# Optimization experiments

Measured on AMD Instinct MI355X. Metric: run time of the kernel, lower is better.

## Reference

```python
import jax, jax.numpy as jnp
from jax import lax

D_MODEL = 1024
BATCH = 32
SEQ = 256
DEPTH = 2
DEC_BATCH = 2
DEC_SEQ = 2048
PAST_LEN = 512

GRID_W = 64
EPS = 1e-6
N_BRANCH = 3
D_RNN = 1024
LRU_HEADS = 8
LRU_BLOCK = D_RNN // LRU_HEADS
LRU_CONV_W = 4
LRU_C = 8.0
N_HEADS = 8
N_KV_HEADS = 2
KV_GROUPS = N_HEADS // N_KV_HEADS
HEAD_DIM = 128
D_ATTN = N_HEADS * HEAD_DIM
D_KV = N_KV_HEADS * HEAD_DIM
WINDOW = 128
BLOCK_Q = 128
ROPE_BASE = 10000.0
NEG_INF = -1e30
D_POOL = 1024
POOL_WINDOWS = (2, 4, 8, 16)
POOL_GROUP = D_POOL // len(POOL_WINDOWS)
D_IN = D_RNN + D_ATTN + 2 * D_KV + D_POOL + N_BRANCH * D_MODEL
D_FF = 2816
FFN_CONV_W = 3


def rmsnorm(x, g):
    xf = x.astype(jnp.float32)
    xf = xf * lax.rsqrt(jnp.mean(xf * xf, axis=-1, keepdims=True) + EPS)
    return xf.astype(x.dtype) * g


def dwconv(x, w, b, pad_left):
    T = x.shape[1]
    width = w.shape[0]
    xp = jnp.pad(x, ((0, 0), (pad_left, width - 1 - pad_left), (0, 0)))
    y = xp[:, 0:T] * w[0]
    for k in range(1, width):
        y = y + xp[:, k:k + T] * w[k]
    return y + b


def linear_scan(a, b, h0):
    b = b.at[:, 0].add(a[:, 0] * h0)

    def combine(left, right):
        a_l, b_l = left
        a_r, b_r = right
        return a_l * a_r, a_r * b_l + b_r

    _, h = lax.associative_scan(combine, (a, b), axis=1)
    return h


def rglru_direction(x, wa, ba, wx, bx, lam, h0):
    B, T, _ = x.shape
    xb = x.reshape(B, T, LRU_HEADS, LRU_BLOCK)
    r = jax.nn.sigmoid(jnp.einsum('bthi,hij->bthj', xb, wa).reshape(B, T, D_RNN) + ba)
    i = jax.nn.sigmoid(jnp.einsum('bthi,hij->bthj', xb, wx).reshape(B, T, D_RNN) + bx)
    log_a = -LRU_C * r * jax.nn.softplus(-lam)
    a = jnp.exp(log_a)
    b = jnp.sqrt(-jnp.expm1(2.0 * log_a)) * (i * x)
    return linear_scan(a, b, h0)


def rglru_bidir(x, p, h0):
    xf = x.astype(jnp.float32)
    h0 = h0.astype(jnp.float32)
    hf = rglru_direction(xf, p['lru_wa'][0], p['lru_ba'][0], p['lru_wx'][0], p['lru_bx'][0],
                         p['lru_lambda'][0], h0[:, 0])
    hb = jnp.flip(rglru_direction(jnp.flip(xf, 1), p['lru_wa'][1], p['lru_ba'][1], p['lru_wx'][1],
                                  p['lru_bx'][1], p['lru_lambda'][1], h0[:, 1]), 1)
    final = jnp.stack([hf[:, -1], hb[:, 0]], axis=1)
    return (hf + hb).astype(x.dtype), final.astype(x.dtype)


def rope_half(x, pos):
    nf = x.shape[-1] // 2
    freqs = ROPE_BASE ** (-jnp.arange(nf, dtype=jnp.float32) / nf)
    ang = pos.astype(jnp.float32)[:, None] * freqs[None, :]
    cos = jnp.cos(ang)[None, :, None, :]
    sin = jnp.sin(ang)[None, :, None, :]
    xf = x.astype(jnp.float32)
    x1, x2 = xf[..., :nf], xf[..., nf:]
    return jnp.concatenate([x1 * cos - x2 * sin, x1 * sin + x2 * cos], axis=-1)


def axial_rope(x):
    T = x.shape[1]
    rows = T // GRID_W
    row, col = jnp.meshgrid(jnp.arange(rows), jnp.arange(GRID_W), indexing='ij')
    half = x.shape[-1] // 2
    out = jnp.concatenate([rope_half(x[..., :half], row.reshape(-1)),
                           rope_half(x[..., half:], col.reshape(-1))], axis=-1)
    return out.astype(x.dtype)


def sink_logits(sink, B):
    return jnp.broadcast_to(sink.astype(jnp.float32).reshape(1, N_KV_HEADS, KV_GROUPS, 1, 1),
                            (B, N_KV_HEADS, KV_GROUPS, BLOCK_Q, 1))


def attn_context(q, k, v, sink):
    B, S = q.shape[:2]
    scale = HEAD_DIM ** -0.5
    sink_b = sink_logits(sink, B)

    def block(j):
        qj = lax.dynamic_slice_in_dim(q, j * BLOCK_Q, BLOCK_Q, axis=1)
        qj = qj.reshape(B, BLOCK_Q, N_KV_HEADS, KV_GROUPS, HEAD_DIM)
        s = jnp.einsum('bqkgd,bckd->bkgqc', qj, k).astype(jnp.float32) * scale
        pr = jax.nn.softmax(jnp.concatenate([s, sink_b], axis=-1), axis=-1)[..., :S]
        o = jnp.einsum('bkgqc,bckd->bqkgd', pr.astype(v.dtype), v)
        return o.reshape(B, BLOCK_Q, D_ATTN)

    out = lax.map(block, jnp.arange(S // BLOCK_Q))
    return jnp.transpose(out, (1, 0, 2, 3)).reshape(B, S, D_ATTN)


def attn_latent(q, k, v, kc, vc, sink):
    B, T = q.shape[:2]
    Lc = kc.shape[1]
    span = BLOCK_Q + 2 * WINDOW
    scale = HEAD_DIM ** -0.5
    kp = jnp.pad(k, ((0, 0), (WINDOW, WINDOW), (0, 0), (0, 0)))
    vp = jnp.pad(v, ((0, 0), (WINDOW, WINDOW), (0, 0), (0, 0)))
    sink_b = sink_logits(sink, B)

    def block(j):
        start = j * BLOCK_Q
        qj = lax.dynamic_slice_in_dim(q, start, BLOCK_Q, axis=1)
        qj = qj.reshape(B, BLOCK_Q, N_KV_HEADS, KV_GROUPS, HEAD_DIM)
        kj = lax.dynamic_slice_in_dim(kp, start, span, axis=1)
        vj = lax.dynamic_slice_in_dim(vp, start, span, axis=1)
        qpos = start + jnp.arange(BLOCK_Q)
        kpos = start - WINDOW + jnp.arange(span)
        valid = ((jnp.abs(qpos[:, None] - kpos[None, :]) <= WINDOW)
                 & (kpos >= 0)[None, :] & (kpos < T)[None, :])
        s_w = jnp.einsum('bqkgd,bwkd->bkgqw', qj, kj).astype(jnp.float32) * scale
        s_w = jnp.where(valid, s_w, NEG_INF)
        s_c = jnp.einsum('bqkgd,bckd->bkgqc', qj, kc).astype(jnp.float32) * scale
        pr = jax.nn.softmax(jnp.concatenate([s_w, s_c, sink_b], axis=-1), axis=-1)
        o = (jnp.einsum('bkgqw,bwkd->bqkgd', pr[..., :span].astype(vj.dtype), vj)
             + jnp.einsum('bkgqc,bckd->bqkgd', pr[..., span:span + Lc].astype(vc.dtype), vc))
        return o.reshape(B, BLOCK_Q, D_ATTN)

    out = lax.map(block, jnp.arange(T // BLOCK_Q))
    return jnp.transpose(out, (1, 0, 2, 3)).reshape(B, T, D_ATTN)


def multiscale_pool(x, w, scale):
    B, T, _ = x.shape
    xf = x.astype(jnp.float32)
    csum = jnp.concatenate([jnp.zeros((B, 1, D_POOL), jnp.float32), jnp.cumsum(xf, axis=1)], axis=1)
    t = jnp.arange(T)
    parts = []
    for gi, win in enumerate(POOL_WINDOWS):
        c0, c1 = gi * POOL_GROUP, (gi + 1) * POOL_GROUP
        lo = jnp.clip(t - win // 2, 0, T)
        hi = jnp.clip(t + win // 2, 0, T)
        cnt = (hi - lo).astype(jnp.float32)[None, :, None]
        mean = (csum[:, hi, c0:c1] - csum[:, lo, c0:c1]) / cnt
        parts.append(mean - xf[..., c0:c1])
    pooled = jnp.stack(parts, axis=2).astype(x.dtype)
    y = jnp.einsum('btgi,gij->btgj', pooled, w).reshape(B, T, D_POOL)
    return y * scale


def trunk_layer(x, mod, p, ctx_k, ctx_v, ctx_h):
    latent = ctx_k is not None
    B, T, _ = x.shape
    shift1, scale1, gate1, shift2, scale2, gate2 = jnp.split(mod, 6, axis=-1)
    h = rmsnorm(x, p['norm1']) * (1.0 + scale1) + shift1
    proj = h @ p['w_in']
    s0 = D_RNN
    s1 = s0 + D_ATTN
    s2 = s1 + D_KV
    s3 = s2 + D_KV
    s4 = s3 + D_POOL
    xa, q, k, v, xc, g = (proj[..., :s0], proj[..., s0:s1], proj[..., s1:s2],
                          proj[..., s2:s3], proj[..., s3:s4], proj[..., s4:])
    xa = dwconv(xa, p['lru_conv'], p['lru_conv_b'], LRU_CONV_W // 2)
    h0 = ctx_h if latent else jnp.zeros((B, 2, D_RNN), x.dtype)
    ya, h_final = rglru_bidir(xa, p, h0)
    q = q.reshape(B, T, N_HEADS, HEAD_DIM)
    k = k.reshape(B, T, N_KV_HEADS, HEAD_DIM)
    v = v.reshape(B, T, N_KV_HEADS, HEAD_DIM)
    if latent:
        yb = attn_latent(axial_rope(q), axial_rope(k), v, ctx_k, ctx_v, p['attn_sink'])
    else:
        yb = attn_context(q, k, v, p['attn_sink'])
    yc = multiscale_pool(xc, p['pool_w'], p['pool_scale'])
    gates = jax.nn.sigmoid(g + p['b_gate']).reshape(B, T, N_BRANCH, D_MODEL)
    merged = (gates[:, :, 0] * (ya @ p['w_branch'][0])
              + gates[:, :, 1] * (yb @ p['w_branch'][1])
              + gates[:, :, 2] * (yc @ p['w_branch'][2]))
    x = x + gate1 * (merged @ p['w_out'])
    h2 = rmsnorm(x, p['norm2']) * (1.0 + scale2) + shift2
    up = h2 @ p['ffn_up']
    gff = dwconv(up[..., :D_FF], p['ffn_conv'], p['ffn_conv_b'], FFN_CONV_W // 2)
    x = x + gate2 * ((jax.nn.gelu(gff) * up[..., D_FF:]) @ p['ffn_down'])
    return x, k, v, h_final


def setup_inputs(seed: int = 0) -> dict:
    key = jax.random.key(seed)
    ks = iter(jax.random.split(key, 32))

    def nrm(shape, s):
        return jax.random.normal(next(ks), shape, jnp.float32) * s

    u = jax.random.uniform(next(ks), (DEPTH, 2, D_RNN), jnp.float32, minval=0.9, maxval=0.999)
    a0 = u ** (1.0 / LRU_C)
    lru_lambda = jnp.log(a0) - jnp.log1p(-a0)
    return {
        'x_prompt': nrm((BATCH, SEQ, D_MODEL), 1.0),
        'x_sample': nrm((DEC_BATCH, DEC_SEQ, D_MODEL), 1.0),
        'cache_k': nrm((DEC_BATCH, DEPTH, PAST_LEN, N_KV_HEADS, HEAD_DIM), 1.0),
        'cache_v': nrm((DEC_BATCH, DEPTH, PAST_LEN, N_KV_HEADS, HEAD_DIM), 1.0),
        'state_lru': nrm((DEC_BATCH, DEPTH, 2, D_RNN), 0.5),
        'c': nrm((DEC_BATCH, D_MODEL), 1.0),
        'c_ctx': nrm((D_MODEL,), 1.0),
        'w_ada': nrm((DEPTH, D_MODEL, 6 * D_MODEL), 0.5 * D_MODEL ** -0.5),
        'b_ada': nrm((DEPTH, 6 * D_MODEL), 0.02),
        'norm1': 1.0 + nrm((DEPTH, D_MODEL), 0.05),
        'norm2': 1.0 + nrm((DEPTH, D_MODEL), 0.05),
        'w_in': nrm((DEPTH, D_MODEL, D_IN), D_MODEL ** -0.5),
        'b_gate': nrm((DEPTH, N_BRANCH * D_MODEL), 0.1),
        'lru_conv': nrm((DEPTH, LRU_CONV_W, D_RNN), LRU_CONV_W ** -0.5),
        'lru_conv_b': nrm((DEPTH, D_RNN), 0.02),
        'lru_wa': nrm((DEPTH, 2, LRU_HEADS, LRU_BLOCK, LRU_BLOCK), LRU_BLOCK ** -0.5),
        'lru_ba': nrm((DEPTH, 2, D_RNN), 0.1),
        'lru_wx': nrm((DEPTH, 2, LRU_HEADS, LRU_BLOCK, LRU_BLOCK), LRU_BLOCK ** -0.5),
        'lru_bx': nrm((DEPTH, 2, D_RNN), 0.1),
        'lru_lambda': lru_lambda,
        'attn_sink': nrm((DEPTH, N_HEADS), 0.5),
        'pool_w': nrm((DEPTH, len(POOL_WINDOWS), POOL_GROUP, POOL_GROUP), POOL_GROUP ** -0.5),
        'pool_scale': 1.0 + nrm((DEPTH, D_POOL), 0.05),
        'w_branch': nrm((DEPTH, N_BRANCH, D_MODEL, D_MODEL), D_MODEL ** -0.5),
        'w_out': nrm((DEPTH, D_MODEL, D_MODEL), D_MODEL ** -0.5),
        'ffn_up': nrm((DEPTH, D_MODEL, 2 * D_FF), D_MODEL ** -0.5),
        'ffn_conv': nrm((DEPTH, FFN_CONV_W, D_FF), FFN_CONV_W ** -0.5),
        'ffn_conv_b': nrm((DEPTH, D_FF), 0.02),
        'ffn_down': nrm((DEPTH, D_FF, D_MODEL), D_FF ** -0.5),
        'final_norm': 1.0 + nrm((D_MODEL,), 0.05),
    }


def reference(x_prompt, x_sample, cache_k, cache_v, state_lru, c, c_ctx, w_ada, b_ada, norm1, norm2,
              w_in, b_gate, lru_conv, lru_conv_b, lru_wa, lru_ba, lru_wx, lru_bx, lru_lambda, attn_sink,
# ... rest of the reference not shown
```

## Files before the change

### kernel.hip

```cpp
#include <hip/hip_runtime.h>
#include <hip/hip_cooperative_groups.h>
#include <cstdio>
namespace cg = cooperative_groups;

#define LAS __attribute__((address_space(3)))
typedef unsigned short bf16_t;
typedef short bf16x8 __attribute__((ext_vector_type(8)));
typedef float f32x4 __attribute__((ext_vector_type(4)));
typedef unsigned u32x4 __attribute__((ext_vector_type(4)));
typedef unsigned u32x2 __attribute__((ext_vector_type(2)));
typedef short bf16x4 __attribute__((ext_vector_type(4)));

constexpr int MROWS = 12288, MCTX = 8192;
constexpr size_t S24 = (size_t)MROWS * 1024 * 2;
constexpr size_t OFF_WIN = 0;
constexpr size_t OFF_WBR = OFF_WIN + (size_t)6656 * 1024 * 2;
constexpr size_t OFF_WOUT = OFF_WBR + (size_t)3 * 1024 * 1024 * 2;
constexpr size_t OFF_WUP = OFF_WOUT + (size_t)1024 * 1024 * 2;
constexpr size_t OFF_WDN = OFF_WUP + (size_t)5632 * 1024 * 2;
constexpr size_t OFF_GW = OFF_WDN + (size_t)1024 * 2816 * 2;
constexpr size_t OFF_PW = OFF_GW + (size_t)2 * 8 * 256 * 128 * 2;
constexpr size_t OFF_MOD = OFF_PW + (size_t)4 * 256 * 256 * 2;
constexpr size_t OFF_CK = OFF_MOD + (size_t)2 * 3 * 6144 * 4;
constexpr size_t OFF_CV = OFF_CK + (size_t)2 * 2 * 512 * 256 * 2;
constexpr size_t OFF_ROPE = OFF_CV + (size_t)2 * 2 * 512 * 256 * 2;
constexpr size_t OFF_SUMM = OFF_ROPE + (size_t)2 * 64 * 32 * 4;
constexpr size_t OFF_BAR = OFF_SUMM + (size_t)2 * 2 * 16 * 1024 * 2 * 4;
constexpr size_t OFF_ACT0 = OFF_BAR + 16384;
constexpr size_t OFF_XAQ = OFF_ACT0;
constexpr size_t OFF_XC = OFF_XAQ + 2 * S24;
constexpr size_t OFF_KB = OFF_XC + S24;
constexpr size_t OFF_VB = OFF_KB + (size_t)MROWS * 256 * 2;
constexpr size_t OFF_GT = OFF_VB + (size_t)MROWS * 256 * 2;
constexpr size_t OFF_YB = OFF_GT + S24;
constexpr size_t OFF_PL = OFF_YB + S24;
constexpr size_t OFF_YA = OFF_PL + S24;
constexpr size_t OFF_H = OFF_YA + S24;
constexpr size_t OFF_END = OFF_H + S24;
constexpr size_t OFF_U = OFF_XAQ;
constexpr size_t OFF_ACT = OFF_PL;
constexpr size_t OUT_K = (size_t)MROWS * 1024;
constexpr size_t OUT_V = OUT_K + (size_t)32 * 2 * 256 * 256;
constexpr size_t OUT_H = OUT_V + (size_t)32 * 2 * 256 * 256;

struct Params {
    const float *x_prompt, *x_sample, *cache_k, *cache_v, *state_lru, *c, *c_ctx, *w_ada, *b_ada, *norm1, *norm2,
        *w_in, *b_gate, *lru_conv, *lru_conv_b, *lru_wa, *lru_ba, *lru_wx, *lru_bx, *lru_lambda, *attn_sink,
        *pool_w, *pool_scale, *w_branch, *w_out, *ffn_up, *ffn_conv, *ffn_conv_b, *ffn_down, *final_norm;
    float* out; unsigned char* ws;
};

__device__ __forceinline__ unsigned short f2bf(float f) { unsigned u = __float_as_uint(f); u += 0x7FFFu + ((u >> 16) & 1u); return (unsigned short)(u >> 16); }
__device__ __forceinline__ float bf2f(unsigned short b) { return __uint_as_float(((unsigned)b) << 16); }
__device__ __forceinline__ unsigned pack2(float a, float b) { return (unsigned)f2bf(a) | ((unsigned)f2bf(b) << 16); }
__device__ __forceinline__ int otid() { int t = threadIdx.x; asm volatile("" : "+v"(t)); return t; }
__device__ __forceinline__ float sigmoidf_(float x) { return __builtin_amdgcn_rcpf(1.0f + __expf(-x)); }

constexpr int HTB = 128 * 64 * 2;
__device__ __forceinline__ int lds_byte(int r, int c) { const int st = (r >> 4) * 2 + (c >> 5), rr = r & 15, cc = c & 31, ob = rr * 64 + cc * 2; return st * 1024 + (ob ^ (((ob >> 9) & 1) << 5)); }
__device__ __forceinline__ void stage_rc(int b, int& R, int& C) { const int st = b / 1024, sb = b % 1024, swz = sb ^ (((sb >> 9) & 1) << 5); R = (st >> 1) * 16 + swz / 64; C = (st & 1) * 32 + (swz % 64) / 2; }

struct Unit { const char* a; const char* b; int pm, pn, z, row0, m192; };
struct Sched {
    const char* A; const char* B; int lda, ldb, acol, nM, nN, G, c, tm;
    __device__ __forceinline__ bool next(int i, Unit& u) const {
        const long L = (long)i * G + c; const int nwg = nM * nN; if (L >= nwg) return false;
        int wgid = (int)L; { const int q = nwg / 8, r = nwg % 8, xcd = wgid % 8, off = wgid / 8; wgid = (xcd < r ? xcd * (q + 1) : r * (q + 1) + (xcd - r) * q) + off; }
        const int nig = 8 * nN, gid = wgid / nig, fm = gid * 8, gsz = (nM - fm) < 8 ? (nM - fm) : 8;
        u.pm = fm + ((wgid % nig) % gsz); u.pn = (wgid % nig) / gsz;
        u.a = A + ((size_t)u.pm * tm * lda + (size_t)u.pn * acol) * 2; u.b = B + (size_t)u.pn * 256 * ldb * 2; u.z = 0; u.row0 = u.pm * tm; u.m192 = (tm == 192); return true;
    }
};
struct MergeSched {
    const char* ws; int lda, ldb, c;
    __device__ __forceinline__ bool next(int i, Unit& u) const {
        if (c >= 192 || i >= 6) return false;
        const int nN = 4;
        int wgid = c; { const int q = 24, xcd = wgid % 8, off = wgid / 8; wgid = xcd * q + off; }
        const int nig = 8 * nN, gid = wgid / nig, fm = gid * 8;
        u.pm = fm + ((wgid % nig) % 8); u.pn = (wgid % nig) / 8; u.z = i; u.row0 = u.pm * 256; u.m192 = 0;
        const int j = i >> 1;
        const size_t aoff = (size_t)u.row0 * 1024 * 2;
        size_t ao = OFF_H, bo = OFF_WIN + (size_t)3584 * 1024 * 2;
        if (i & 1) { bo = OFF_WBR; ao = OFF_YA; if (j == 1) ao = OFF_YB; if (j == 2) ao = OFF_XC; }
        u.a = ws + ao + aoff; u.b = ws + bo + ((size_t)j * 1024 + (size_t)u.pn * 256) * 1024 * 2;
        return true;
    }
};

template <class Epi, class SchedT, bool M192 = false>
__device__ __forceinline__ void gemm_phase(LAS unsigned char* lds, const SchedT& S, const int K_, const Epi& E) {
    int K = K_; asm volatile("" : "+s"(K));
    int tid_ = threadIdx.x; asm volatile("" : "+v"(tid_));
    const int tid = tid_, wid = __builtin_amdgcn_readfirstlane(tid >> 6), lane = tid & 63, wr = wid >> 2, wc = wid & 3, fr = lane & 15, fq = lane >> 4;
    const int nt = K / 64;
    unsigned voffA[2], voffB[2];
#pragma unroll
    for (int i = 0; i < 2; ++i) { int R, C; stage_rc(tid * 16 + i * 8192, R, C); voffA[i] = (unsigned)(R * S.lda + C) * 2u; voffB[i] = (unsigned)(R * S.ldb + C) * 2u; }
    const size_t kstep = 128;
    const size_t hstepA = (size_t)128 * S.lda * 2, hstepB = (size_t)128 * S.ldb * 2;
    const unsigned ldsw = (unsigned)wid * 1024u;
    const int aoff = lds_byte(wr * 64 + fr, fq * 8), boff = lds_byte(wc * 32 + fr, fq * 8);
#define G_SA(b, h) (((b) * 2 + (h)) * HTB)
#define G_SB(b, h) ((4 + (b) * 2 + (h)) * HTB)
#define G_STAGE(bufoff, gbase, voff) do { _Pragma("unroll") for (int _i = 0; _i < 2; ++_i) \
        __builtin_amdgcn_global_load_lds((const unsigned*)((const char*)(gbase) + (voff)[_i]), (LAS unsigned*)(lds + (bufoff) + ldsw + _i * 8192), 16, 0, 0); } while (0)
#define G_LDA(dst, b, h) do { _Pragma("unroll") for (int m = 0; m < 4; ++m) _Pragma("unroll") for (int k = 0; k < 2; ++k) dst[m][k] = *(const LAS bf16x8*)(lds + G_SA(b, h) + aoff + m * 2048 + k * 1024); } while (0)
#define G_LDB(dst, b, h) do { _Pragma("unroll") for (int n = 0; n < 2; ++n) _Pragma("unroll") for (int k = 0; k < 2; ++k) dst[n][k] = *(const LAS bf16x8*)(lds + G_SB(b, h) + boff + n * 2048 + k * 1024); } while (0)
#define G_MMA(ai, bj, At, Bt) do { if (M192 && (ai) == 1 && wr == 1) break; __builtin_amdgcn_s_setprio(1); _Pragma("unroll") for (int m = 0; m < 4; ++m) _Pragma("unroll") for (int n = 0; n < 2; ++n) _Pragma("unroll") for (int k = 0; k < 2; ++k) \
        acc[ai][bj][m][n] = __builtin_amdgcn_mfma_f32_16x16x32_bf16(Bt[n][k], At[m][k], acc[ai][bj][m][n], 0, 0, 0); __builtin_amdgcn_s_setprio(0); } while (0)
#define G_WAIT_V(n) asm volatile("s_waitcnt vmcnt(" #n ")" ::: "memory")
#define G_WAIT_L(n) asm volatile("s_waitcnt lgkmcnt(" #n ")" ::: "memory")
#define G_BAR __builtin_amdgcn_s_barrier()
#define G_SCHED __builtin_amdgcn_sched_barrier(0)
    Unit cur, nxt; int ui = 0;
    if (!S.next(0, cur)) return;
    f32x4 acc[2][2][4][2];
#pragma unroll
    for (int a = 0; a < 2; ++a)
#pragma unroll
        for (int b = 0; b < 2; ++b)
#pragma unroll
            for (int m = 0; m < 4; ++m)
#pragma unroll
                for (int n = 0; n < 2; ++n) acc[a][b][m][n] = (f32x4){0.f, 0.f, 0.f, 0.f};
    bf16x8 At[4][2], B0[2][2], B1[2][2];
    const char* cA = cur.a; const char* cB = cur.b;
    G_STAGE(G_SB(0, 0), cB, voffB); G_STAGE(G_SA(0, 0), cA, voffA); G_STAGE(G_SB(0, 1), cB + hstepB, voffB); G_STAGE(G_SA(0, 1), cA + hstepA, voffA);
    if (wr == 1) G_BAR;
    G_WAIT_V(4); G_BAR;
    G_STAGE(G_SB(1, 0), cB + kstep, voffB); G_STAGE(G_SA(1, 0), cA + kstep, voffA); G_STAGE(G_SB(1, 1), cB + hstepB + kstep, voffB);
    G_WAIT_V(6); G_BAR;
    for (;;) {
        const bool has_next = S.next(ui + 1, nxt);
        const char* nA = has_next ? nxt.a : cA; const char* nB = has_next ? nxt.b : cB;
        for (int t = 0; t < nt; t += 2) {
            const bool last = (t == nt - 2);
// ... 311 lines not shown
__device__ void final_norm_phase(float* X, const float* __restrict__ gw) {
    const int tid = otid(); const int lane = tid & 63, wv = blockIdx.x * 8 + (tid >> 6), nw = gridDim.x * 8;
    for (int row = wv; row < MROWS; row += nw) {
        f32x4 v[4]; float ss = 0.f;
#pragma unroll
        for (int i = 0; i < 4; ++i) { v[i] = *(const f32x4*)(X + (size_t)row * 1024 + i * 256 + lane * 4); ss += v[i][0] * v[i][0] + v[i][1] * v[i][1] + v[i][2] * v[i][2] + v[i][3] * v[i][3]; }
#pragma unroll
        for (int o = 32; o >= 1; o >>= 1) ss += __shfl_xor(ss, o);
        const float rstd = rsqrtf(ss * (1.0f / 1024.0f) + 1e-6f);
#pragma unroll
        for (int i = 0; i < 4; ++i) { const int col = i * 256 + lane * 4; const f32x4 g = *(const f32x4*)(gw + col);
            f32x4 h;
#pragma unroll
            for (int e = 0; e < 4; ++e) h[e] = v[i][e] * rstd * g[e];
            *(f32x4*)(X + (size_t)row * 1024 + col) = h; }
    }
}

__device__ void pool_phase(const bf16_t* __restrict__ XC, bf16_t* __restrict__ PL) {
    const int tid = otid();
    for (int idx = blockIdx.x * 512 + tid; idx < (MROWS / 16) * 128; idx += gridDim.x * 512) {
        const int rs = (idx >> 7) * 16, ch = (idx & 127) * 8, g = ch >> 8, half = 1 << g;
        const int T = rs < MCTX ? 256 : 2048, row0 = rs < MCTX ? (rs & ~255) : MCTX + ((rs - MCTX) & ~2047), tl0 = rs - row0;
        const bf16_t* base = XC + (size_t)row0 * 1024 + ch;
        float s[8];
#pragma unroll
        for (int e = 0; e < 8; ++e) s[e] = 0.f;
        { const int lo = max(tl0 - half, 0), hi = min(tl0 + half, T);
          for (int t = lo; t < hi; ++t) { const bf16x8 x = *(const bf16x8*)(base + (size_t)t * 1024);
#pragma unroll
              for (int e = 0; e < 8; ++e) s[e] += bf2f((unsigned short)x[e]); } }
#pragma unroll 4
        for (int i = 0; i < 16; ++i) {
            const int t = tl0 + i;
            const int lo = max(t - half, 0), hi = min(t + half, T);
            const bf16x8 xs = *(const bf16x8*)(base + (size_t)t * 1024);
            const float inv = 1.0f / (float)(hi - lo);
            u32x4 o; o.x = pack2(s[0] * inv - bf2f((unsigned short)xs[0]), s[1] * inv - bf2f((unsigned short)xs[1])); o.y = pack2(s[2] * inv - bf2f((unsigned short)xs[2]), s[3] * inv - bf2f((unsigned short)xs[3]));
            o.z = pack2(s[4] * inv - bf2f((unsigned short)xs[4]), s[5] * inv - bf2f((unsigned short)xs[5])); o.w = pack2(s[6] * inv - bf2f((unsigned short)xs[6]), s[7] * inv - bf2f((unsigned short)xs[7]));
            *(u32x4*)(PL + (size_t)(row0 + t) * 1024 + ch) = o;
            if (t + half < T) { const bf16x8 x = *(const bf16x8*)(base + (size_t)(t + half) * 1024);
#pragma unroll
                for (int e = 0; e < 8; ++e) s[e] += bf2f((unsigned short)x[e]); }
            if (t - half >= 0) { const bf16x8 x = *(const bf16x8*)(base + (size_t)(t - half) * 1024);
#pragma unroll
                for (int e = 0; e < 8; ++e) s[e] -= bf2f((unsigned short)x[e]); }
        }
    }
}
__device__ __forceinline__ float gelu_tanh(float x) { const float y = 0.7978845608028654f * (x + 0.044715f * x * x * x); const float t = 1.0f - 2.0f * __builtin_amdgcn_rcpf(1.0f + __expf(2.0f * y)); return 0.5f * x * (1.0f + t); }
__device__ void act_phase(const bf16_t* __restrict__ U, bf16_t* __restrict__ ACT, const float* __restrict__ cw, const float* __restrict__ cb) {
    const int tid = otid();
    for (int idx = blockIdx.x * 512 + tid; idx < (MROWS / 16) * 352; idx += gridDim.x * 512) {
        const int rs = (idx / 352) * 16, ch = (idx % 352) * 8;
        const int T = rs < MCTX ? 256 : 2048, row0 = rs < MCTX ? (rs & ~255) : MCTX + ((rs - MCTX) & ~2047), tl0 = rs - row0;
        float w0[8], w1[8], w2[8], bb[8];
#pragma unroll
        for (int e = 0; e < 8; ++e) { w0[e] = cw[ch + e]; w1[e] = cw[2816 + ch + e]; w2[e] = cw[5632 + ch + e]; bb[e] = cb[ch + e]; }
        const bf16_t* up = U + (size_t)rs * 5632 + ch;
        const bf16x8 zero = (bf16x8){0, 0, 0, 0, 0, 0, 0, 0};
        bf16x8 um = tl0 > 0 ? *(const bf16x8*)(up - 5632) : zero;
        bf16x8 u0 = *(const bf16x8*)up;
#pragma unroll 4
        for (int i = 0; i < 16; ++i) {
            const bf16x8 un = (tl0 + i < T - 1) ? *(const bf16x8*)(up + (size_t)(i + 1) * 5632) : zero;
            const bf16x8 vv = *(const bf16x8*)(up + (size_t)i * 5632 + 2816);
            float r[8];
#pragma unroll
            for (int e = 0; e < 8; ++e) { const float gff = w0[e] * bf2f((unsigned short)um[e]) + w1[e] * bf2f((unsigned short)u0[e]) + w2[e] * bf2f((unsigned short)un[e]) + bb[e];
                r[e] = gelu_tanh(gff) * bf2f((unsigned short)vv[e]); }
            u32x4 o; o.x = pack2(r[0], r[1]); o.y = pack2(r[2], r[3]); o.z = pack2(r[4], r[5]); o.w = pack2(r[6], r[7]);
            *(u32x4*)(ACT + (size_t)(rs + i) * 2816 + ch) = o;
            um = u0; u0 = un;
        }
    }
}

__device__ __forceinline__ void rope8(bf16x8& x1, bf16x8& x2, const float* __restrict__ cs, const float* __restrict__ sn) {
#pragma unroll
    for (int e = 0; e < 8; ++e) { const float a = bf2f((unsigned short)x1[e]), b = bf2f((unsigned short)x2[e]); const float c = cs[e], s = sn[e];
        x1[e] = (short)f2bf(a * c - b * s); x2[e] = (short)f2bf(a * s + b * c); }
}
constexpr int VT_OFF = 64 * 272;
constexpr int ABUF = 64 * 272 + 128 * 144;
__device__ void attn_unit(const Params& P, int l, int u, LAS unsigned char* lds) {
    int tid_ = threadIdx.x; asm volatile("" : "+v"(tid_));
    const int tid = tid_, w = tid >> 6, lane = tid & 63, fr = lane & 15, fq = lane >> 4;
    const bf16_t* Q = (const bf16_t*)(P.ws + OFF_XAQ) + (size_t)MROWS * 1024;
    const bf16_t* KB = (const bf16_t*)(P.ws + OFF_KB); const bf16_t* VB = (const bf16_t*)(P.ws + OFF_VB);
    const bf16_t* CK = (const bf16_t*)(P.ws + OFF_CK); const bf16_t* CV = (const bf16_t*)(P.ws + OFF_CV);
    bf16_t* YB = (bf16_t*)(P.ws + OFF_YB);
    bool lat; int head, row0, T, qstart, bidx;
    if (u < 256) { lat = true; bidx = u >> 7; const int rem = u & 127; head = rem >> 4; qstart = (rem & 15) * 128; T = 2048; row0 = MCTX + bidx * 2048; }
    else { const int v = u - 256; lat = false; bidx = 0; const int seq = v >> 4, rem = v & 15; head = rem >> 1; qstart = (rem & 1) * 128; T = 256; row0 = seq * 256; }
    const int kvh = head >> 2;
    const int qpos = qstart + w * 16 + fr;
    bf16x8 qf[4];
    { const bf16_t* qp = Q + (size_t)(row0 + qpos) * 1024 + head * 128 + fq * 8;
#pragma unroll
      for (int kk = 0; kk < 4; ++kk) qf[kk] = *(const bf16x8*)(qp + kk * 32); }
    float m_run = P.attn_sink[l * 8 + head]; float l_run = (fq == 0) ? 1.0f : 0.0f;
    f32x4 o[8];
#pragma unroll
    for (int dt = 0; dt < 8; ++dt) o[dt] = (f32x4){0.f, 0.f, 0.f, 0.f};
    int wlo = 0, nwt = 4;
    if (lat) { wlo = max(0, qstart - 128); const int whi = min(T, qstart + 256); nwt = (whi - wlo) >> 6; }
    const int ntiles = nwt + (lat ? 8 : 0);
    const float scale = 0.08838834764831845f;
    const int lkey = tid >> 3, lp = tid & 7;
    bf16x8 rk[2][2], rv[2][2];
    auto tile_load = [&](int ti, bf16x8 (&k_)[2], bf16x8 (&v_)[2]) {
        const bf16_t* ksrc; const bf16_t* vsrc;
        if (ti < nwt) { const int k0 = wlo + ti * 64; ksrc = KB + (size_t)(row0 + k0) * 256 + kvh * 128; vsrc = VB + (size_t)(row0 + k0) * 256 + kvh * 128; }
        else { const int k0 = (ti - nwt) * 64; const size_t o_ = ((size_t)((l * 2 + bidx) * 512 + k0)) * 256 + kvh * 128; ksrc = CK + o_; vsrc = CV + o_; }
        const bf16_t* kr = ksrc + (size_t)lkey * 256; k_[0] = *(const bf16x8*)(kr + lp * 8); k_[1] = *(const bf16x8*)(kr + (lp + 8) * 8);
        v_[0] = *(const bf16x8*)(vsrc + (size_t)lane * 256 + w * 8); v_[1] = *(const bf16x8*)(vsrc + (size_t)lane * 256 + (w + 8) * 8); };
    auto tile_store = [&](int b, const bf16x8 (&k_)[2], const bf16x8 (&v_)[2]) {
        LAS unsigned char* kb_ = lds + b * ABUF; LAS unsigned char* vb_ = kb_ + VT_OFF;
        *(LAS bf16x8*)(kb_ + lkey * 272 + lp * 16) = k_[0]; *(LAS bf16x8*)(kb_ + lkey * 272 + (lp + 8) * 16) = k_[1];
#pragma unroll
        for (int e = 0; e < 8; ++e) { *(LAS bf16_t*)(vb_ + (w * 8 + e) * 144 + lane * 2) = (bf16_t)v_[0][e]; *(LAS bf16_t*)(vb_ + ((w + 8) * 8 + e) * 144 + lane * 2) = (bf16_t)v_[1][e]; } };
    tile_load(0, rk[0], rv[0]);
    tile_load(1, rk[1], rv[1]);
    __syncthreads();
    tile_store(0, rk[0], rv[0]);
    tile_load(2, rk[0], rv[0]);
#pragma unroll 2
    for (int ti = 0; ti < ntiles; ++ti) {
        const bool win = ti < nwt; const int k0 = win ? wlo + ti * 64 : (ti - nwt) * 64;
        __syncthreads();
        if ((ti & 1) == 0) { if (ti + 1 < ntiles) tile_store(1, rk[1], rv[1]); if (ti + 3 < ntiles) tile_load(ti + 3, rk[1], rv[1]); }
        else { if (ti + 1 < ntiles) tile_store(0, rk[0], rv[0]); if (ti + 3 < ntiles) tile_load(ti + 3, rk[0], rv[0]); }
        LAS unsigned char* kb_ = lds + (ti & 1) * ABUF; LAS unsigned char* vb_ = kb_ + VT_OFF;
        f32x4 s[4];
#pragma unroll
        for (int nt = 0; nt < 4; ++nt) { s[nt] = (f32x4){0.f, 0.f, 0.f, 0.f};
#pragma unroll
            for (int kk = 0; kk < 4; ++kk) { const bf16x8 a = *(const LAS bf16x8*)(kb_ + (nt * 16 + fr) * 272 + kk * 64 + fq * 16); s[nt] = __builtin_amdgcn_mfma_f32_16x16x32_bf16(a, qf[kk], s[nt], 0, 0, 0); } }
        float mt = -3.0e38f;
#pragma unroll
        for (int nt = 0; nt < 4; ++nt)
#pragma unroll
            for (int j = 0; j < 4; ++j) { float v = s[nt][j] * scale;
                if (lat && win) { const int kp = k0 + nt * 16 + fq * 4 + j; const int dd = qpos - kp; if (dd > 128 || dd < -128) v = -1.0e30f; }
                s[nt][j] = v; mt = fmaxf(mt, v); }
        mt = fmaxf(mt, __shfl_xor(mt, 16)); mt = fmaxf(mt, __shfl_xor(mt, 32));
        const float mn = fmaxf(m_run, mt); const float alpha = __expf(m_run - mn); m_run = mn;
        float ps = 0.f;
#pragma unroll
        for (int nt = 0; nt < 4; ++nt)
#pragma unroll
            for (int j = 0; j < 4; ++j) { const float p = __expf(s[nt][j] - mn); ps += p; s[nt][j] = p; }
        l_run = l_run * alpha + ps;
#pragma unroll
        for (int dt = 0; dt < 8; ++dt) o[dt] = o[dt] * alpha;
#pragma unroll
        for (int s2 = 0; s2 < 2; ++s2) {
            u32x4 pu; pu[0] = pack2(s[2 * s2][0], s[2 * s2][1]); pu[1] = pack2(s[2 * s2][2], s[2 * s2][3]); pu[2] = pack2(s[2 * s2 + 1][0], s[2 * s2 + 1][1]); pu[3] = pack2(s[2 * s2 + 1][2], s[2 * s2 + 1][3]);
            const bf16x8 pf = __builtin_bit_cast(bf16x8, pu);
#pragma unroll
            for (int dt = 0; dt < 8; ++dt) {
                const bf16x4 lo = *(const LAS bf16x4*)(vb_ + (dt * 16 + fr) * 144 + (s2 * 32 + fq * 4) * 2);
                const bf16x4 hi = *(const LAS bf16x4*)(vb_ + (dt * 16 + fr) * 144 + (s2 * 32 + 16 + fq * 4) * 2);
                const bf16x8 af = __builtin_shufflevector(lo, hi, 0, 1, 2, 3, 4, 5, 6, 7);
                o[dt] = __builtin_amdgcn_mfma_f32_16x16x32_bf16(af, pf, o[dt], 0, 0, 0);
            }
        }
    }
    float lt = l_run; lt += __shfl_xor(lt, 16); lt += __shfl_xor(lt, 32);
    const float inv = 1.0f / lt;
    bf16_t* yp = YB + (size_t)(row0 + qpos) * 1024 + head * 128 + fq * 4;
#pragma unroll
    for (int dt = 0; dt < 8; ++dt) { uint2 pk; pk.x = pack2(o[dt][0] * inv, o[dt][1] * inv); pk.y = pack2(o[dt][2] * inv, o[dt][3] * inv); *(uint2*)(yp + dt * 16) = pk; }
}

constexpr int YT_OFF = 256 * 272;
template <int MODE, int D, int NSC>
__device__ __forceinline__ void lru_dir(const Params& P, int l, int s, int cchunk, int h, LAS unsigned char* lds, int w, int fr, int fq) {
    const bool lat = s >= 32; const int row0 = lat ? MCTX + (s - 32) * 2048 : s * 256; const int t0 = cchunk * (NSC * 64);
    constexpr int NCH = 2048 / (NSC * 64);
    const bf16_t* GW = (const bf16_t*)(P.ws + OFF_GW);
    bf16_t* YA = (bf16_t*)(P.ws + OFF_YA);
    float* SUMM = (float*)(P.ws + OFF_SUMM);
    const int chl = 16 * w + fr, ch = h * 128 + chl;
    bf16x8 bwa[4], bwx[4];
    { const bf16_t* gp = GW + ((size_t)(D * 8 + h) * 256 + chl) * 128 + fq * 8;
#pragma unroll
      for (int kk = 0; kk < 4; ++kk) { bwa[kk] = *(const bf16x8*)(gp + kk * 32); bwx[kk] = *(const bf16x8*)(gp + 128 * 128 + kk * 32); } }
    const int pidx = (l * 2 + D) * 1024 + ch;
    const float ba = P.lru_ba[pidx], bx = P.lru_bx[pidx];
    const float lam = P.lru_lambda[pidx];
    const float c8 = -8.0f * log1pf(expf(-lam));
    float carry = 0.f;
    if (MODE == 0 && lat) {
        const int b = s - 32;
        carry = P.state_lru[((size_t)(b * 2 + l) * 2 + D) * 1024 + ch];
        if (D == 0) { for (int cc = 0; cc < cchunk; ++cc) { const float* sp = SUMM + ((size_t)((b * 2 + 0) * 16 + cc) * 1024 + ch) * 2; carry = sp[1] + sp[0] * carry; } }
        else { for (int cc = NCH - 1; cc > cchunk; --cc) { const float* sp = SUMM + ((size_t)((b * 2 + 1) * 16 + cc) * 1024 + ch) * 2; carry = sp[1] + sp[0] * carry; } }
    }
    float ptot = 1.0f;
#pragma unroll 1
    for (int sci = 0; sci < NSC; ++sci) {
        const int sc = D == 0 ? sci : NSC - 1 - sci;
        f32x4 r[4], g[4];
#pragma unroll
        for (int m = 0; m < 4; ++m) { r[m] = (f32x4){0.f, 0.f, 0.f, 0.f}; g[m] = (f32x4){0.f, 0.f, 0.f, 0.f};
#pragma unroll
            for (int kk = 0; kk < 4; ++kk) { const bf16x8 a = *(const LAS bf16x8*)(lds + (sc * 64 + m * 16 + fr) * 272 + kk * 64 + fq * 16);
                r[m] = __builtin_amdgcn_mfma_f32_16x16x32_bf16(a, bwa[kk], r[m], 0, 0, 0); g[m] = __builtin_amdgcn_mfma_f32_16x16x32_bf16(a, bwx[kk], g[m], 0, 0, 0); } }
#pragma unroll
        for (int mi = 0; mi < 4; ++mi) {
            const int m = D == 0 ? mi : 3 - mi;
            float av[4], bv[4];
#pragma unroll
            for (int j = 0; j < 4; ++j) {
                const float ea = 1.0f + __expf(-(r[m][j] + ba)), eb = 1.0f + __expf(-(g[m][j] + bx));
                const float inv = __builtin_amdgcn_rcpf(ea * eb);
                const float rr = inv * eb, ii = inv * ea;
                const float la = c8 * rr; const float a = __expf(la); const float z = 2.0f * la;
                const float em = (z > -0.05f) ? -z * (1.0f + z * (0.5f + z * (0.16666667f + z * 0.041666667f))) : 1.0f - a * a;
                const float x = bf2f(*(const LAS bf16_t*)(lds + (sc * 64 + m * 16 + fq * 4 + j) * 272 + chl * 2));
                av[j] = a; bv[j] = __builtin_amdgcn_sqrtf(em) * ii * x;
            }
            float p4, h4;
            p4 = av[0] * av[1] * av[2] * av[3];
            if (D == 0) h4 = ((bv[0] * av[1] + bv[1]) * av[2] + bv[2]) * av[3] + bv[3];
            else h4 = ((bv[3] * av[2] + bv[2]) * av[1] + bv[1]) * av[0] + bv[0];
            float pq[4], hq[4];
#pragma unroll
            for (int f = 0; f < 4; ++f) { pq[f] = __shfl(p4, fr + 16 * f); hq[f] = __shfl(h4, fr + 16 * f); }
            float cin = carry, mycin = 0.f;
#pragma unroll
            for (int fi = 0; fi < 4; ++fi) { const int f = D == 0 ? fi : 3 - fi; if (f == fq) mycin = cin; cin = hq[f] + pq[f] * cin; }
            carry = cin;
            if (MODE == 1) ptot *= pq[0] * pq[1] * pq[2] * pq[3];
            if (MODE == 0) {
                float hh = mycin; float y[4];
#pragma unroll
                for (int ji = 0; ji < 4; ++ji) { const int j = D == 0 ? ji : 3 - ji; hh = av[j] * hh + bv[j]; y[j] = hh; }
#pragma unroll
                for (int j = 0; j < 4; ++j) {
                    LAS bf16_t* yp = (LAS bf16_t*)(lds + YT_OFF + (sc * 64 + m * 16 + fq * 4 + j) * 272 + chl * 2);
                    if (D == 0) *yp = f2bf(y[j]);
                    else *yp = f2bf(bf2f(*yp) + y[j]);
                }
            }
// ... 45 lines not shown
            *(u32x4*)(YA + (size_t)(row0 + t0 + t) * 1024 + h * 128 + ck * 8) = v; }
    }
}

#define XB_TMO      128
#define XB_XCNT(j)  (256  + 64 * (j))
#define XB_XSUB(j)  (1280 + 64 * (j))
#define XB_XGEN(j)  (2304 + 64 * (j))
#define XB_TOP      3328
#define XB_TOPGEN   3392
#define XCD_BAR_WORDS 3456
#define XB_SPIN_CAP (1u << 18)
__device__ __forceinline__ unsigned xb_ld(unsigned* p)              { return __hip_atomic_load(p, __ATOMIC_RELAXED, __HIP_MEMORY_SCOPE_AGENT); }
__device__ __forceinline__ unsigned xb_add(unsigned* p, unsigned v) { return __hip_atomic_fetch_add(p, v, __ATOMIC_RELAXED, __HIP_MEMORY_SCOPE_AGENT); }
__device__ __forceinline__ unsigned xb_xcc_id() { return (unsigned)__builtin_amdgcn_s_getreg((3 << 11) | 20) & 0xFu; }
#define XB_SPIN(cond, bar) do { unsigned _sp = 0; while (cond) { __builtin_amdgcn_s_sleep(1); \
    if ((++_sp & 255u) == 0u) { if (xb_ld(&(bar)[XB_TMO])) break; if (_sp > XB_SPIN_CAP) { atomicAdd(&(bar)[XB_TMO], 1u); break; } } } } while (0)
struct XcdBarrier { unsigned* bar; unsigned x; volatile LAS unsigned* st; };
__device__ __forceinline__ XcdBarrier xcd_barrier_post(unsigned* bar, volatile LAS unsigned* st) {
    XcdBarrier b; b.bar = bar; b.x = xb_xcc_id(); b.st = st;
    if (threadIdx.x == 0) (void)xb_add(&bar[XB_XCNT(b.x)], 1u);
    return b;
}
__device__ __forceinline__ void xcd_barrier_complete(unsigned* bar, unsigned x, unsigned& nloc, unsigned& nx) {
    const unsigned G = gridDim.x * gridDim.y * gridDim.z;
    unsigned sum, cnt, mine, sp = 0u;
    for (;;) {
        sum = 0u; cnt = 0u; mine = 0u;
#pragma unroll
        for (unsigned j = 0; j < 16; ++j) { const unsigned c = xb_ld(&bar[XB_XCNT(j)]); sum += c; cnt += (c > 0u) ? 1u : 0u; mine = (j == x) ? c : mine; }
        if (sum == G) break;
        __builtin_amdgcn_s_sleep(1);
        if ((++sp & 255u) == 0u) { if (xb_ld(&bar[XB_TMO])) break; if (sp > XB_SPIN_CAP) { atomicAdd(&bar[XB_TMO], 1u); break; } }
    }
    nloc = mine > 0u ? mine : 1u; nx = cnt > 0u ? cnt : 1u;
}
__device__ __noinline__ void xcd_barrier_(unsigned* bbar, unsigned bx, volatile LAS unsigned* bst) {
    XcdBarrier b; b.bar = bbar; b.x = bx; b.st = bst;
    asm volatile("s_waitcnt vmcnt(0)" ::: "memory");
    __syncthreads();
    if (threadIdx.x == 0) {
        unsigned* bar = b.bar;
        __builtin_amdgcn_s_waitcnt(0);
        unsigned nloc = b.st[0], nx = b.st[1];
        if (nloc == 0u) { xcd_barrier_complete(bar, b.x, nloc, nx); b.st[0] = nloc; b.st[1] = nx; }
        const unsigned old = xb_add(&bar[XB_XSUB(b.x)], 1u);
        const unsigned gen = old / nloc;
        if (old + 1u == (gen + 1u) * nloc) {
            __builtin_amdgcn_fence(__ATOMIC_RELEASE, "agent");
            asm volatile("s_waitcnt vmcnt(0)" ::: "memory");
            const unsigned og = xb_add(&bar[XB_TOP], 1u);
            const unsigned tg = og / nx;
            if (og + 1u == (tg + 1u) * nx) xb_add(&bar[XB_TOPGEN], 1u);
            else XB_SPIN(xb_ld(&bar[XB_TOPGEN]) == tg, bar);
            __builtin_amdgcn_fence(__ATOMIC_ACQUIRE, "agent");
            xb_add(&bar[XB_XGEN(b.x)], 1u);
            asm volatile("s_waitcnt vmcnt(0)" ::: "memory");
        } else {
            XB_SPIN(xb_ld(&bar[XB_XGEN(b.x)]) == gen, bar);
            __builtin_amdgcn_fence(__ATOMIC_ACQUIRE, "agent");
            asm volatile("s_waitcnt vmcnt(0)" ::: "memory");
        }
    }
    __syncthreads();
}

#ifndef REPMASK
#define REPMASK 0
#endif
#define REPLOOP(i) _Pragma("unroll 1") for (int rep_ = 0; rep_ < 1 + ((REPMASK >> (i)) & 1); ++rep_)
__global__ __launch_bounds__(512, 2) void mega(Params P) {
    extern __shared__ __attribute__((aligned(16))) unsigned char shm[];
    LAS unsigned char* lds = (LAS unsigned char*)shm;
    cg::grid_group grid = cg::this_grid();
    if (threadIdx.x == 0) *(LAS u32x4*)(lds + 147456) = (u32x4){0u, 0u, 0u, 0u};
    __syncthreads();
    const XcdBarrier xb = xcd_barrier_post((unsigned*)(P.ws + OFF_BAR), (volatile LAS unsigned*)(lds + 147456));
    const int G = gridDim.x, c = blockIdx.x;
    unsigned char* ws = P.ws;
    float* X = P.out;
    bf16_t* H = (bf16_t*)(ws + OFF_H);
    const float* MOD = (const float*)(ws + OFF_MOD);

    phase0(P, lds);
    grid.sync();
    for (int l = 0; l < 2; ++l) {
        const float* mod = MOD + (size_t)l * 3 * 6144;
        const bool hide = (G == 256);
        { const int te = hide ? (l == 0 ? 1856 : 0) : 4992; if (te > 0) convert_weights(P, l, lds, 0, te, c, G); }
        REPLOOP(1) norm_phase(X, P.norm1 + l * 1024, mod, 0, 1024, H);
        xcd_barrier_(xb.bar, xb.x, xb.st);
        REPLOOP(2) { Sched S{(const char*)H, (const char*)(ws + OFF_WIN), 1024, 1024, 0, 48, 14, G, c, 256};
          EpiIn E{(bf16_t*)(ws + OFF_XAQ), (bf16_t*)(ws + OFF_XC), (bf16_t*)(ws + OFF_KB), (bf16_t*)(ws + OFF_VB), P.out + OUT_K, P.out + OUT_V, (const float*)(ws + OFF_ROPE), l};
          gemm_phase(lds, S, 1024, E); }
        if (hide && l == 0 && c >= 160) convert_weights(P, l, lds, 1856, 2624, c - 160, G - 160);
        xcd_barrier_(xb.bar, xb.x, xb.st);
        REPLOOP(3) pool_phase((const bf16_t*)(ws + OFF_XC), (bf16_t*)(ws + OFF_PL));
        for (int it = c; it < 1280; it += G) {
            if (it < 256) { REPLOOP(4) attn_unit(P, l, it, lds); }
            else if (it < 512) { const int v = it - 256; REPLOOP(5) lru_unit<0, 4>(P, l, v >> 3, 0, v & 7, lds); }
            else if (it < 768) { const int q = it - 512; REPLOOP(5) lru_unit<1, 2>(P, l, 32 + (q >> 7), (q >> 3) & 15, q & 7, lds); }
            else { REPLOOP(7) attn_unit(P, l, it - 768 + 256, lds); }
        }
        xcd_barrier_(xb.bar, xb.x, xb.st);
        { Sched S{(const char*)(ws + OFF_PL), (const char*)(ws + OFF_PW), 1024, 256, 256, 48, 4, G, c, 256};
          EpiPool E{(bf16_t*)(ws + OFF_XC), P.pool_scale + l * 1024};
          gemm_phase(lds, S, 256, E); }
#ifndef NO_LRU
        for (int it = G - 1 - c; it < 256; it += G) lru_unit<0, 2>(P, l, 32 + (it >> 7), (it >> 3) & 15, it & 7, lds);
#endif
        xcd_barrier_(xb.bar, xb.x, xb.st);
        REPLOOP(6) { MergeSched S{(const char*)ws, 1024, 1024, c};
          EpiMerge E{(bf16_t*)(ws + OFF_GT), P.b_gate + l * 3072, (float*)(ws + OFF_XAQ), (bf16_t*)(ws + OFF_PL)};
          gemm_phase(lds, S, 1024, E); }
        if (hide && c >= 192) convert_weights(P, l, lds, 2624, 4992, c - 192, G - 192);
        xcd_barrier_(xb.bar, xb.x, xb.st);
        { Sched S{(const char*)(ws + OFF_PL), (const char*)(ws + OFF_WOUT), 1024, 1024, 0, 64, 4, G, c, 192};
          EpiRes E{X, mod, 2048};
          gemm_phase<EpiRes, Sched, true>(lds, S, 1024, E); }
        xcd_barrier_(xb.bar, xb.x, xb.st);
        norm_phase(X, P.norm2 + l * 1024, mod, 3072, 4096, H);
        xcd_barrier_(xb.bar, xb.x, xb.st);
        REPLOOP(9) { Sched S{(const char*)H, (const char*)(ws + OFF_WUP), 1024, 1024, 0, 48, 22, G, c, 256};
          EpiBf E{(bf16_t*)(ws + OFF_U), 5632};
          gemm_phase(lds, S, 1024, E); }
        if (hide && l == 0 && c >= 32) convert_weights(P, l + 1, lds, 0, 2624, c - 32, G - 32);
        xcd_barrier_(xb.bar, xb.x, xb.st);
        REPLOOP(10) act_phase((const bf16_t*)(ws + OFF_U), (bf16_t*)(ws + OFF_ACT), P.ffn_conv + (size_t)l * 3 * 2816, P.ffn_conv_b + l * 2816);
        xcd_barrier_(xb.bar, xb.x, xb.st);
        { Sched S{(const char*)(ws + OFF_ACT), (const char*)(ws + OFF_WDN), 2816, 2816, 0, 64, 4, G, c, 192};
          EpiRes E{X, mod, 5120};
          gemm_phase<EpiRes, Sched, true>(lds, S, 2816, E); }
        xcd_barrier_(xb.bar, xb.x, xb.st);
    }
    final_norm_phase(X, P.final_norm);
}

extern "C" void kernel_launch(void* const* d_in, const int* in_sizes, int n_in, void* d_out, int out_size, void* d_ws, size_t ws_size, hipStream_t stream) {
    constexpr size_t kDynLds = 147456 + 16;
    static int grid_blocks = 0;
    if (!grid_blocks) {
        int dev = 0, cus = 0, per_cu = 0;
        hipGetDevice(&dev);
        hipDeviceGetAttribute(&cus, hipDeviceAttributeMultiprocessorCount, dev);
        hipFuncSetAttribute((const void*)mega, hipFuncAttributeMaxDynamicSharedMemorySize, (int)kDynLds);
        hipOccupancyMaxActiveBlocksPerMultiprocessor(&per_cu, mega, 512, kDynLds);
        if (per_cu < 1) per_cu = 1;
        if (per_cu > 1) per_cu = 1;
        grid_blocks = cus * per_cu;
    }
    Params p{};
    const float** pp = (const float**)&p;
    for (int i = 0; i < 30; ++i) pp[i] = (const float*)d_in[i];
    p.out = (float*)d_out; p.ws = (unsigned char*)d_ws;
    if (ws_size < OFF_END) { fprintf(stderr, "workspace too small: %zu < %zu\n", ws_size, (size_t)OFF_END); }
    hipMemsetAsync((unsigned char*)d_ws + OFF_BAR, 0, 16384, stream);
    void* args[] = {&p};
    hipError_t e = hipLaunchCooperativeKernel((void*)mega, dim3(grid_blocks), dim3(512), args, kDynLds, stream);
    if (e != hipSuccess) fprintf(stderr, "cooperative launch failed: %s (grid %d)\n", hipGetErrorString(e), grid_blocks);
}
```

Before: 1.979 ms.

## Use hardware bf16 conversion and transposed LDS reads for attention V tiles

Replaces the software round-to-nearest float-to-bf16 routine with the compiler's vector bf16 conversion, which can lower to the packed conversion instruction. The attention V tile is now stored row-major with vector stores, and the PV MFMA operand is fetched with ds_read_tr16_b64 transposed LDS reads. Before, the tile was transposed with scalar 16-bit LDS stores. K rows are permuted to match the new key ordering, and the window mask position math is updated to follow. REPLOOP probe wrappers are also added around phase0 and the barriers; these are likely no-ops by default.

```diff
diff --git a/kernel.hip b/kernel.hip
--- a/kernel.hip
+++ b/kernel.hip
@@ -50,9 +50,11 @@
     float* out; unsigned char* ws;
 };
 
-__device__ __forceinline__ unsigned short f2bf(float f) { unsigned u = __float_as_uint(f); u += 0x7FFFu + ((u >> 16) & 1u); return (unsigned short)(u >> 16); }
+typedef float f32x2_ __attribute__((ext_vector_type(2)));
+typedef __bf16 bf16x2_ __attribute__((ext_vector_type(2)));
+__device__ __forceinline__ unsigned pack2(float a, float b) { const f32x2_ v = {a, b}; const bf16x2_ r = __builtin_convertvector(v, bf16x2_); return __builtin_bit_cast(unsigned, r); }
+__device__ __forceinline__ unsigned short f2bf(float f) { return (unsigned short)(pack2(f, f) & 0xffffu); }
 __device__ __forceinline__ float bf2f(unsigned short b) { return __uint_as_float(((unsigned)b) << 16); }
-__device__ __forceinline__ unsigned pack2(float a, float b) { return (unsigned)f2bf(a) | ((unsigned)f2bf(b) << 16); }
 __device__ __forceinline__ int otid() { int t = threadIdx.x; asm volatile("" : "+v"(t)); return t; }
 __device__ __forceinline__ float sigmoidf_(float x) { return __builtin_amdgcn_rcpf(1.0f + __expf(-x)); }
 
@@ -530,7 +532,7 @@
         x1[e] = (short)f2bf(a * c - b * s); x2[e] = (short)f2bf(a * s + b * c); }
 }
 constexpr int VT_OFF = 64 * 272;
-constexpr int ABUF = 64 * 272 + 128 * 144;
+constexpr int ABUF = 64 * 272 + 64 * 288;
 __device__ void attn_unit(const Params& P, int l, int u, LAS unsigned char* lds) {
     int tid_ = threadIdx.x; asm volatile("" : "+v"(tid_));
     const int tid = tid_, w = tid >> 6, lane = tid & 63, fr = lane & 15, fq = lane >> 4;
@@ -562,12 +564,12 @@
         if (ti < nwt) { const int k0 = wlo + ti * 64; ksrc = KB + (size_t)(row0 + k0) * 256 + kvh * 128; vsrc = VB + (size_t)(row0 + k0) * 256 + kvh * 128; }
         else { const int k0 = (ti - nwt) * 64; const size_t o_ = ((size_t)((l * 2 + bidx) * 512 + k0)) * 256 + kvh * 128; ksrc = CK + o_; vsrc = CV + o_; }
         const bf16_t* kr = ksrc + (size_t)lkey * 256; k_[0] = *(const bf16x8*)(kr + lp * 8); k_[1] = *(const bf16x8*)(kr + (lp + 8) * 8);
-        v_[0] = *(const bf16x8*)(vsrc + (size_t)lane * 256 + w * 8); v_[1] = *(const bf16x8*)(vsrc + (size_t)lane * 256 + (w + 8) * 8); };
+        const bf16_t* vr = vsrc + (size_t)lkey * 256; v_[0] = *(const bf16x8*)(vr + lp * 8); v_[1] = *(const bf16x8*)(vr + (lp + 8) * 8); };
+    const int krow = (lkey & 32) | ((lkey & 4) << 2) | ((lkey & 24) >> 1) | (lkey & 3);
     auto tile_store = [&](int b, const bf16x8 (&k_)[2], const bf16x8 (&v_)[2]) {
         LAS unsigned char* kb_ = lds + b * ABUF; LAS unsigned char* vb_ = kb_ + VT_OFF;
-        *(LAS bf16x8*)(kb_ + lkey * 272 + lp * 16) = k_[0]; *(LAS bf16x8*)(kb_ + lkey * 272 + (lp + 8) * 16) = k_[1];
-#pragma unroll
-        for (int e = 0; e < 8; ++e) { *(LAS bf16_t*)(vb_ + (w * 8 + e) * 144 + lane * 2) = (bf16_t)v_[0][e]; *(LAS bf16_t*)(vb_ + ((w + 8) * 8 + e) * 144 + lane * 2) = (bf16_t)v_[1][e]; } };
+        *(LAS bf16x8*)(kb_ + krow * 272 + lp * 16) = k_[0]; *(LAS bf16x8*)(kb_ + krow * 272 + (lp + 8) * 16) = k_[1];
+        *(LAS bf16x8*)(vb_ + lkey * 288 + lp * 16) = v_[0]; *(LAS bf16x8*)(vb_ + lkey * 288 + (lp + 8) * 16) = v_[1]; };
     tile_load(0, rk[0], rv[0]);
     tile_load(1, rk[1], rv[1]);
     __syncthreads();
@@ -590,7 +592,7 @@
         for (int nt = 0; nt < 4; ++nt)
 #pragma unroll
             for (int j = 0; j < 4; ++j) { float v = s[nt][j] * scale;
-                if (lat && win) { const int kp = k0 + nt * 16 + fq * 4 + j; const int dd = qpos - kp; if (dd > 128 || dd < -128) v = -1.0e30f; }
+                if (lat && win) { const int kp = k0 + 32 * (nt >> 1) + 8 * fq + 4 * (nt & 1) + j; const int dd = qpos - kp; if (dd > 128 || dd < -128) v = -1.0e30f; }
                 s[nt][j] = v; mt = fmaxf(mt, v); }
         mt = fmaxf(mt, __shfl_xor(mt, 16)); mt = fmaxf(mt, __shfl_xor(mt, 32));
         const float mn = fmaxf(m_run, mt); const float alpha = __expf(m_run - mn); m_run = mn;
@@ -608,8 +610,8 @@
             const bf16x8 pf = __builtin_bit_cast(bf16x8, pu);
 #pragma unroll
             for (int dt = 0; dt < 8; ++dt) {
-                const bf16x4 lo = *(const LAS bf16x4*)(vb_ + (dt * 16 + fr) * 144 + (s2 * 32 + fq * 4) * 2);
-                const bf16x4 hi = *(const LAS bf16x4*)(vb_ + (dt * 16 + fr) * 144 + (s2 * 32 + 16 + fq * 4) * 2);
+                const bf16x4 lo = __builtin_amdgcn_ds_read_tr16_b64_v4i16((LAS bf16x4*)(vb_ + (s2 * 32 + fq * 8 + (fr >> 2)) * 288 + (dt * 16 + (fr & 3) * 4) * 2));
+                const bf16x4 hi = __builtin_amdgcn_ds_read_tr16_b64_v4i16((LAS bf16x4*)(vb_ + (s2 * 32 + fq * 8 + 4 + (fr >> 2)) * 288 + (dt * 16 + (fr & 3) * 4) * 2));
                 const bf16x8 af = __builtin_shufflevector(lo, hi, 0, 1, 2, 3, 4, 5, 6, 7);
                 o[dt] = __builtin_amdgcn_mfma_f32_16x16x32_bf16(af, pf, o[dt], 0, 0, 0);
             }
@@ -821,19 +823,19 @@
     bf16_t* H = (bf16_t*)(ws + OFF_H);
     const float* MOD = (const float*)(ws + OFF_MOD);
 
-    phase0(P, lds);
+    REPLOOP(12) phase0(P, lds);
     grid.sync();
     for (int l = 0; l < 2; ++l) {
         const float* mod = MOD + (size_t)l * 3 * 6144;
         const bool hide = (G == 256);
         { const int te = hide ? (l == 0 ? 1856 : 0) : 4992; if (te > 0) convert_weights(P, l, lds, 0, te, c, G); }
         REPLOOP(1) norm_phase(X, P.norm1 + l * 1024, mod, 0, 1024, H);
-        xcd_barrier_(xb.bar, xb.x, xb.st);
+        REPLOOP(11) xcd_barrier_(xb.bar, xb.x, xb.st);
         REPLOOP(2) { Sched S{(const char*)H, (const char*)(ws + OFF_WIN), 1024, 1024, 0, 48, 14, G, c, 256};
           EpiIn E{(bf16_t*)(ws + OFF_XAQ), (bf16_t*)(ws + OFF_XC), (bf16_t*)(ws + OFF_KB), (bf16_t*)(ws + OFF_VB), P.out + OUT_K, P.out + OUT_V, (const float*)(ws + OFF_ROPE), l};
           gemm_phase(lds, S, 1024, E); }
         if (hide && l == 0 && c >= 160) convert_weights(P, l, lds, 1856, 2624, c - 160, G - 160);
-        xcd_barrier_(xb.bar, xb.x, xb.st);
+        REPLOOP(11) xcd_barrier_(xb.bar, xb.x, xb.st);
         REPLOOP(3) pool_phase((const bf16_t*)(ws + OFF_XC), (bf16_t*)(ws + OFF_PL));
         for (int it = c; it < 1280; it += G) {
             if (it < 256) { REPLOOP(4) attn_unit(P, l, it, lds); }
@@ -841,36 +843,36 @@
             else if (it < 768) { const int q = it - 512; REPLOOP(5) lru_unit<1, 2>(P, l, 32 + (q >> 7), (q >> 3) & 15, q & 7, lds); }
             else { REPLOOP(7) attn_unit(P, l, it - 768 + 256, lds); }
         }
-        xcd_barrier_(xb.bar, xb.x, xb.st);
+        REPLOOP(11) xcd_barrier_(xb.bar, xb.x, xb.st);
         { Sched S{(const char*)(ws + OFF_PL), (const char*)(ws + OFF_PW), 1024, 256, 256, 48, 4, G, c, 256};
           EpiPool E{(bf16_t*)(ws + OFF_XC), P.pool_scale + l * 1024};
           gemm_phase(lds, S, 256, E); }
 #ifndef NO_LRU
         for (int it = G - 1 - c; it < 256; it += G) lru_unit<0, 2>(P, l, 32 + (it >> 7), (it >> 3) & 15, it & 7, lds);
 #endif
-        xcd_barrier_(xb.bar, xb.x, xb.st);
+        REPLOOP(11) xcd_barrier_(xb.bar, xb.x, xb.st);
         REPLOOP(6) { MergeSched S{(const char*)ws, 1024, 1024, c};
           EpiMerge E{(bf16_t*)(ws + OFF_GT), P.b_gate + l * 3072, (float*)(ws + OFF_XAQ), (bf16_t*)(ws + OFF_PL)};
           gemm_phase(lds, S, 1024, E); }
         if (hide && c >= 192) convert_weights(P, l, lds, 2624, 4992, c - 192, G - 192);
-        xcd_barrier_(xb.bar, xb.x, xb.st);
+        REPLOOP(11) xcd_barrier_(xb.bar, xb.x, xb.st);
         { Sched S{(const char*)(ws + OFF_PL), (const char*)(ws + OFF_WOUT), 1024, 1024, 0, 64, 4, G, c, 192};
           EpiRes E{X, mod, 2048};
           gemm_phase<EpiRes, Sched, true>(lds, S, 1024, E); }
-        xcd_barrier_(xb.bar, xb.x, xb.st);
+        REPLOOP(11) xcd_barrier_(xb.bar, xb.x, xb.st);
         norm_phase(X, P.norm2 + l * 1024, mod, 3072, 4096, H);
-        xcd_barrier_(xb.bar, xb.x, xb.st);
+        REPLOOP(11) xcd_barrier_(xb.bar, xb.x, xb.st);
         REPLOOP(9) { Sched S{(const char*)H, (const char*)(ws + OFF_WUP), 1024, 1024, 0, 48, 22, G, c, 256};
           EpiBf E{(bf16_t*)(ws + OFF_U), 5632};
           gemm_phase(lds, S, 1024, E); }
         if (hide && l == 0 && c >= 32) convert_weights(P, l + 1, lds, 0, 2624, c - 32, G - 32);
-        xcd_barrier_(xb.bar, xb.x, xb.st);
+        REPLOOP(11) xcd_barrier_(xb.bar, xb.x, xb.st);
         REPLOOP(10) act_phase((const bf16_t*)(ws + OFF_U), (bf16_t*)(ws + OFF_ACT), P.ffn_conv + (size_t)l * 3 * 2816, P.ffn_conv_b + l * 2816);
-        xcd_barrier_(xb.bar, xb.x, xb.st);
+        REPLOOP(11) xcd_barrier_(xb.bar, xb.x, xb.st);
         { Sched S{(const char*)(ws + OFF_ACT), (const char*)(ws + OFF_WDN), 2816, 2816, 0, 64, 4, G, c, 192};
           EpiRes E{X, mod, 5120};
           gemm_phase<EpiRes, Sched, true>(lds, S, 2816, E); }
-        xcd_barrier_(xb.bar, xb.x, xb.st);
+        REPLOOP(11) xcd_barrier_(xb.bar, xb.x, xb.st);
     }
     final_norm_phase(X, P.final_norm);
 }
```

Result: faster. 1.910 ms (-3.5%).
